# Kernel optimization log

Hardware: AMD Instinct MI355X
Metric: run time of the kernel (lower is better)

Reference implementation:

```python
import jax, jax.numpy as jnp
from jax import lax
import numpy as np

D_MODEL = 1024
BATCH = 8
SEQ = 2048
DEPTH = 4
DEC_BATCH = 128
DEC_SEQ = 8
PAST_LEN = 16384

N_MIXERS = 2
EXPAND = 2
D_INNER = EXPAND * D_MODEL
HEAD_DIM = 64
N_HEADS = D_INNER // HEAD_DIM
N_GROUPS = 8
HEADS_PER_GROUP = N_HEADS // N_GROUPS
D_STATE = 128
CONV_WIDTH = 4
CONV_DIM = D_INNER + 2 * N_GROUPS * D_STATE
D_IN_PROJ = 2 * D_INNER + 2 * N_GROUPS * D_STATE + N_HEADS
CHUNK = 128
POOL_WIDTH = EXPAND * D_MODEL
POOL_WINDOWS = (2, 4, 8, 16)
N_POOL_GROUPS = len(POOL_WINDOWS)
POOL_GROUP_DIM = POOL_WIDTH // N_POOL_GROUPS
POOL_STATE = max(POOL_WINDOWS) - 1
N_SSD_LAYERS = (DEPTH + 1) // 2
N_POOL_LAYERS = DEPTH // 2
EPS = 1e-6


def rmsnorm(x, g):
    xf = x.astype(jnp.float32)
    return xf * lax.rsqrt(jnp.mean(xf * xf, axis=-1, keepdims=True) + EPS) * g.astype(jnp.float32)


def ssd_scan(x, dt, A, B, C, h0):
    b, L, H, P = x.shape
    T = min(CHUNK, L)
    nc = L // T
    G, R, N = N_GROUPS, HEADS_PER_GROUP, D_STATE
    x = x.reshape(b, nc, T, G, R, P)
    dt = dt.reshape(b, nc, T, G, R)
    B = B.reshape(b, nc, T, G, N)
    C = C.reshape(b, nc, T, G, N)
    acum = jnp.cumsum(dt * A.reshape(G, R), axis=2)
    seg = acum[:, :, :, None] - acum[:, :, None, :]
    mask = jnp.tril(jnp.ones((T, T), dtype=bool))[:, :, None, None]
    decay = jnp.where(mask, jnp.exp(jnp.where(mask, seg, 0.0)), 0.0)
    CB = jnp.einsum('bctgn,bcsgn->bctsg', C, B)
    xdt = x * dt[..., None]
    y_intra = jnp.einsum('bctsgr,bcsgrp->bctgrp', CB[..., None] * decay, xdt)
    decay_end = jnp.exp(acum[:, :, -1:] - acum)
    chunk_states = jnp.einsum('bctgn,bctgr,bctgrp->bcgrpn', B, decay_end, xdt)
    chunk_decay = jnp.exp(acum[:, :, -1])

    def step(h, inp):
        s, d = inp
        return d[..., None, None] * h + s, h

    h_final, h_prev = lax.scan(step, h0.reshape(b, G, R, P, N),
                               (jnp.moveaxis(chunk_states, 1, 0), jnp.moveaxis(chunk_decay, 1, 0)))
    h_prev = jnp.moveaxis(h_prev, 0, 1)
    y_inter = jnp.einsum('bctgn,bctgr,bcgrpn->bctgrp', C, jnp.exp(acum), h_prev)
    y = (y_intra + y_inter).reshape(b, L, H, P)
    return y, h_final.reshape(b, H, P, N)


def ssd_branch(h, conv_prev, ssm_prev, w_in, conv_w, conv_b, dt_bias, a_log, d_skip, norm_g, w_out):
    b, L, _ = h.shape
    zxbcdt = h @ w_in
    z = zxbcdt[..., :D_INNER]
    xbc = zxbcdt[..., D_INNER:D_INNER + CONV_DIM].astype(jnp.float32)
    dt_raw = zxbcdt[..., D_INNER + CONV_DIM:].astype(jnp.float32)
    xp = jnp.concatenate([conv_prev.astype(jnp.float32), xbc], axis=1)
    conv = conv_b.astype(jnp.float32) + sum(xp[:, k:k + L] * conv_w[k].astype(jnp.float32)
                                            for k in range(CONV_WIDTH))
    new_conv = xp[:, -(CONV_WIDTH - 1):]
    xbc_act = jax.nn.silu(conv)
    xs = xbc_act[..., :D_INNER].reshape(b, L, N_HEADS, HEAD_DIM)
    Bm = xbc_act[..., D_INNER:D_INNER + N_GROUPS * D_STATE].reshape(b, L, N_GROUPS, D_STATE)
    Cm = xbc_act[..., D_INNER + N_GROUPS * D_STATE:].reshape(b, L, N_GROUPS, D_STATE)
    dt = jax.nn.softplus(dt_raw + dt_bias.astype(jnp.float32))
    A = -jnp.exp(a_log.astype(jnp.float32))
    y, new_ssm = ssd_scan(xs, dt, A, Bm, Cm, ssm_prev.astype(jnp.float32))
    y = (y + d_skip.astype(jnp.float32)[:, None] * xs).reshape(b, L, D_INNER)
    gated = (y * jax.nn.silu(z.astype(jnp.float32))).reshape(b, L, N_GROUPS, D_INNER // N_GROUPS)
    gated = gated * lax.rsqrt(jnp.mean(gated * gated, axis=-1, keepdims=True) + EPS)
    gated = gated.reshape(b, L, D_INNER) * norm_g.astype(jnp.float32)
    return gated.astype(h.dtype) @ w_out, new_conv, new_ssm


def pool_branch(h, pool_prev, start_pos, w_in, w_group, ch_scale, w_out):
    b, L, _ = h.shape
    uz = h @ w_in
    u = uz[..., :POOL_WIDTH].astype(jnp.float32)
    z = uz[..., POOL_WIDTH:].astype(jnp.float32)
    up = jnp.concatenate([pool_prev.astype(jnp.float32), u], axis=1)
    cs = jnp.concatenate([jnp.zeros((b, 1, POOL_WIDTH), jnp.float32), jnp.cumsum(up, axis=1)], axis=1)
    off = POOL_STATE + 1
    pos = start_pos + jnp.arange(L)
    groups = []
    for g, w in enumerate(POOL_WINDOWS):
        sl = slice(g * POOL_GROUP_DIM, (g + 1) * POOL_GROUP_DIM)
        win_sum = cs[:, off:off + L, sl] - cs[:, off - w:off - w + L, sl]
        cnt = jnp.minimum(w, pos + 1).astype(jnp.float32)[None, :, None]
        groups.append(win_sum / cnt - u[..., sl])
    pooled = jnp.stack(groups, axis=2)
    mixed = jnp.einsum('blgc,gcd->blgd', pooled, w_group.astype(jnp.float32)).reshape(b, L, POOL_WIDTH)
    mixed = mixed * ch_scale.astype(jnp.float32) * jax.nn.silu(z)
    return mixed.astype(h.dtype) @ w_out, up[:, -POOL_STATE:]


def trunk(x, c, start_pos, ssm_in, conv_in, pool_in, ada_w, ada_b, norm_g,
          ssd_w_in, ssd_conv_w, ssd_conv_b, ssd_dt_bias, ssd_a_log, ssd_d, ssd_norm_g, ssd_w_out,
          pool_w_in, pool_w_group, pool_scale, pool_w_out, final_norm_g):
    new_ssm, new_conv, new_pool = [], [], []
    sc = jax.nn.silu(c.astype(jnp.float32))
    for i in range(DEPTH):
        mod = sc @ ada_w[i].astype(jnp.float32) + ada_b[i].astype(jnp.float32)
        shift, scale, gate = jnp.split(mod, 3, axis=-1)
        hn = (rmsnorm(x, norm_g[i]) * (1.0 + scale[:, None]) + shift[:, None]).astype(x.dtype)
        j = i // N_MIXERS
        if i % N_MIXERS == 0:
            out, cv, st = ssd_branch(hn, conv_in[j], ssm_in[j], ssd_w_in[j], ssd_conv_w[j], ssd_conv_b[j],
                                     ssd_dt_bias[j], ssd_a_log[j], ssd_d[j], ssd_norm_g[j], ssd_w_out[j])
            new_conv.append(cv)
            new_ssm.append(st)
        else:
            out, ps = pool_branch(hn, pool_in[j], start_pos, pool_w_in[j], pool_w_group[j],
                                  pool_scale[j], pool_w_out[j])
            new_pool.append(ps)
        x = (x.astype(jnp.float32) + (1.0 + gate[:, None]) * out.astype(jnp.float32)).astype(x.dtype)
    y = rmsnorm(x, final_norm_g).astype(x.dtype)
    return y, jnp.stack(new_ssm), jnp.stack(new_conv), jnp.stack(new_pool)


def setup_inputs(seed: int = 0) -> dict:
    key = jax.random.key(seed)
    ks = jax.random.split(key, 24)
    nrm = lambda k, shape, s: jax.random.normal(k, shape, jnp.float32) * s
    dt0 = jnp.exp(jax.random.uniform(ks[10], (N_SSD_LAYERS, N_HEADS), jnp.float32,
                                     np.log(1e-3), np.log(1e-1)))
    return {
        "x_prompt": nrm(ks[0], (BATCH, SEQ, D_MODEL), 1.0),
        "x_sample": nrm(ks[1], (DEC_BATCH, DEC_SEQ, D_MODEL), 1.0),
        "state_ssm": nrm(ks[2], (N_SSD_LAYERS, DEC_BATCH, N_HEADS, HEAD_DIM, D_STATE), 0.1),
        "state_conv": nrm(ks[3], (N_SSD_LAYERS, DEC_BATCH, CONV_WIDTH - 1, CONV_DIM), 1.0),
        "state_pool": nrm(ks[4], (N_POOL_LAYERS, DEC_BATCH, POOL_STATE, POOL_WIDTH), 1.0),
        "c_prompt": nrm(ks[5], (BATCH, D_MODEL), 1.0),
        "c_sample": nrm(ks[6], (DEC_BATCH, D_MODEL), 1.0),
        "ada_w": nrm(ks[7], (DEPTH, D_MODEL, 3 * D_MODEL), 0.1 * D_MODEL ** -0.5),
        "ada_b": nrm(ks[8], (DEPTH, 3 * D_MODEL), 0.02),
        "norm_g": 1.0 + nrm(ks[9], (DEPTH, D_MODEL), 0.02),
        "ssd_w_in": nrm(ks[11], (N_SSD_LAYERS, D_MODEL, D_IN_PROJ), D_MODEL ** -0.5),
        "ssd_conv_w": nrm(ks[12], (N_SSD_LAYERS, CONV_WIDTH, CONV_DIM), CONV_WIDTH ** -0.5),
        "ssd_conv_b": nrm(ks[13], (N_SSD_LAYERS, CONV_DIM), 0.02),
        "ssd_dt_bias": dt0 + jnp.log(-jnp.expm1(-dt0)),
        "ssd_a_log": jnp.log(jax.random.uniform(ks[14], (N_SSD_LAYERS, N_HEADS), jnp.float32, 1.0, 16.0)),
        "ssd_d": 1.0 + nrm(ks[15], (N_SSD_LAYERS, N_HEADS), 0.02),
        "ssd_norm_g": 1.0 + nrm(ks[16], (N_SSD_LAYERS, D_INNER), 0.02),
        "ssd_w_out": nrm(ks[17], (N_SSD_LAYERS, D_INNER, D_MODEL), D_INNER ** -0.5),
        "pool_w_in": nrm(ks[18], (N_POOL_LAYERS, D_MODEL, 2 * POOL_WIDTH), D_MODEL ** -0.5),
        "pool_w_group": nrm(ks[19], (N_POOL_LAYERS, N_POOL_GROUPS, POOL_GROUP_DIM, POOL_GROUP_DIM), POOL_GROUP_DIM ** -0.5),
        "pool_scale": 1.0 + nrm(ks[20], (N_POOL_LAYERS, POOL_WIDTH), 0.1),
        "pool_w_out": nrm(ks[21], (N_POOL_LAYERS, POOL_WIDTH, D_MODEL), POOL_WIDTH ** -0.5),
        "final_norm_g": 1.0 + nrm(ks[22], (D_MODEL,), 0.02),
    }


def reference(x_prompt, x_sample, state_ssm, state_conv, state_pool, c_prompt, c_sample,
              ada_w, ada_b, norm_g, ssd_w_in, ssd_conv_w, ssd_conv_b, ssd_dt_bias, ssd_a_log, ssd_d,
              ssd_norm_g, ssd_w_out, pool_w_in, pool_w_group, pool_scale, pool_w_out, final_norm_g):
    weights = (ada_w, ada_b, norm_g, ssd_w_in, ssd_conv_w, ssd_conv_b, ssd_dt_bias, ssd_a_log, ssd_d,
               ssd_norm_g, ssd_w_out, pool_w_in, pool_w_group, pool_scale, pool_w_out, final_norm_g)
    b = x_prompt.shape[0]
    ssm0 = jnp.zeros((N_SSD_LAYERS, b, N_HEADS, HEAD_DIM, D_STATE), jnp.float32)
    conv0 = jnp.zeros((N_SSD_LAYERS, b, CONV_WIDTH - 1, CONV_DIM), jnp.float32)
    pool0 = jnp.zeros((N_POOL_LAYERS, b, POOL_STATE, POOL_WIDTH), jnp.float32)
    y_prompt, ssm_p, conv_p, pool_p = trunk(x_prompt, c_prompt, 0, ssm0, conv0, pool0, *weights)
    y_sample, ssm_s, conv_s, pool_s = trunk(x_sample, c_sample, PAST_LEN, state_ssm, state_conv,
                                            state_pool, *weights)
    return (y_prompt, y_sample, ssm_p, conv_p, pool_p, ssm_s, conv_s, pool_s)
```

## Files before the change

kernel.hip:

```cpp
#include <hip/hip_runtime.h>
#include <hip/hip_cooperative_groups.h>
#include <cstdio>
namespace cg = cooperative_groups;

#ifndef REP_PROMPT
#define REP_PROMPT 1
#endif
#define LAS __attribute__((address_space(3)))
typedef unsigned short bf16_t;
typedef short bf16x8 __attribute__((ext_vector_type(8)));
typedef float f32x4 __attribute__((ext_vector_type(4)));
typedef float f32x16 __attribute__((ext_vector_type(16)));
typedef unsigned u32x4 __attribute__((ext_vector_type(4)));
typedef unsigned u32x2 __attribute__((ext_vector_type(2)));
typedef float f32x2 __attribute__((ext_vector_type(2)));

constexpr int MP = 16384, MT = 17408, DM = 1024;
constexpr int ZXW = 6144;
constexpr size_t O_SSM_P = 17825792, O_CONV_P = 22020096, O_POOL_P = 22216704, O_SSM_S = 22708224, O_CONV_S = 89817088, O_POOL_S = 92962816;

constexpr size_t WS_WT_SSD_IN = 0;
constexpr size_t WS_WT_SSD_OUT = WS_WT_SSD_IN + 2ull * 6400 * 1024 * 2;
constexpr size_t WS_WT_POOL_IN = WS_WT_SSD_OUT + 2ull * 1024 * 2048 * 2;
constexpr size_t WS_WT_POOL_G = WS_WT_POOL_IN + 2ull * 4096 * 1024 * 2;
constexpr size_t WS_WT_POOL_OUT = WS_WT_POOL_G + 2ull * 2048 * 512 * 2;
constexpr size_t WS_WT_ADA = WS_WT_POOL_OUT + 2ull * 1024 * 2048 * 2;
constexpr size_t WS_AC = WS_WT_ADA + 12288ull * 1024 * 2;
constexpr size_t WS_SHIFTA = WS_AC + 256ull * 1024 * 2;
constexpr size_t WS_MOD = WS_SHIFTA + 4ull * 256 * 1024 * 2;
constexpr size_t WS_SB = WS_MOD + 136ull * 12288 * 4;
constexpr size_t WS_APRIME = WS_SB + 4ull * 136 * 6400 * 4;
constexpr size_t WS_SSQ = WS_APRIME + 17408ull * 1024 * 2;
constexpr size_t WS_XW = WS_SSQ + 17408ull * 16 * 4;
constexpr size_t WS_ZX = WS_XW + 17408ull * 1024 * 4;
constexpr size_t WS_DTRAW = WS_ZX + 17408ull * 6144 * 2;
constexpr size_t WS_YG = WS_DTRAW + 17408ull * 32 * 4;
constexpr size_t WS_A2 = WS_YG + 17408ull * 2048 * 2;
constexpr size_t WS_BAR = WS_A2 + 17408ull * 2048 * 2;
constexpr size_t WS_END = WS_BAR + 16384;

constexpr int LDS_XB = 149760;
constexpr int LDS_BYTES = 149776;

struct WJob { const float* src; long long doff; int K, N, tiles_n, tile_begin; };
struct WTab { WJob wj[20]; int wtiles; int pad0; };
constexpr int NWJ = 20;
struct Params {
    const float* in[23];
    float* out;
    unsigned char* ws;
};

__device__ __forceinline__ unsigned cvt_pk_bf16(float lo, float hi) { unsigned r; asm("v_cvt_pk_bf16_f32 %0, %1, %2" : "=v"(r) : "v"(lo), "v"(hi)); return r; }
__device__ __forceinline__ float bf_lo(unsigned u) { return __uint_as_float(u << 16); }
__device__ __forceinline__ float bf_hi(unsigned u) { return __uint_as_float(u & 0xffff0000u); }
__device__ __forceinline__ float bf2f(bf16_t b) { return __uint_as_float(((unsigned)b) << 16); }
__device__ __forceinline__ float silu_f(float v) { return v * __builtin_amdgcn_rcpf(1.f + __expf(-v)); }
__device__ __forceinline__ f32x2 silu2(f32x2 v) { const f32x2 e = v * (-1.44269504f); f32x2 d; d.x = __builtin_amdgcn_exp2f(e.x); d.y = __builtin_amdgcn_exp2f(e.y); d = d + 1.f; f32x2 r; r.x = __builtin_amdgcn_rcpf(d.x); r.y = __builtin_amdgcn_rcpf(d.y); return v * r; }
__device__ __forceinline__ float softplus_f(float v) { return v > 20.f ? v : log1pf(__expf(v)); }
__device__ __forceinline__ int otid() { int t = threadIdx.x; asm volatile("" : "+v"(t)); return t; }
__device__ __forceinline__ int row_b(int r) { return r < MP ? (r >> 11) : 8 + ((r - MP) >> 3); }
__device__ __forceinline__ u32x4 pack8(f32x4 a, f32x4 b) { u32x4 r; r.x = cvt_pk_bf16(a.x, a.y); r.y = cvt_pk_bf16(a.z, a.w); r.z = cvt_pk_bf16(b.x, b.y); r.w = cvt_pk_bf16(b.z, b.w); return r; }

namespace pg8 {
constexpr int BM = 256, BK = 64, HALF = 128, HTB = HALF * BK * 2, STAGE_BYTES = 8 * HTB, NXCD = 8, WGM = 8;
__device__ __forceinline__ int lds_byte(int r, int c) { const int st = (r >> 4) * 2 + (c >> 5), rr = r & 15, cc = c & 31, ob = rr * 64 + cc * 2; return st * 1024 + (ob ^ (((ob >> 9) & 1) << 5)); }
__device__ __forceinline__ void stage_rc(int b, int& R, int& C) { const int st = b / 1024, sb = b % 1024, swz = sb ^ (((sb >> 9) & 1) << 5); R = (st >> 1) * 16 + swz / 64; C = (st & 1) * 32 + (swz % 64) / 2; }
__device__ __forceinline__ int perm32(int rho) { const int n = rho >> 4, i = rho & 15; return 8 * (i >> 2) + 4 * n + (i & 3); }

struct Unit { int pm, pn, q; const char* A; const char* B; };

__device__ __forceinline__ void static_unit(int L, int nM, int nN, int& pm, int& pn) {
    const int nwg = nM * nN;
    int wgid = L; { const int q = nwg / NXCD, r = nwg % NXCD, xcd = wgid % NXCD, off = wgid / NXCD; wgid = (xcd < r ? xcd * (q + 1) : r * (q + 1) + (xcd - r) * q) + off; }
    const int nig = WGM * nN, gid = wgid / nig, fm = gid * WGM, gsz = (nM - fm) < WGM ? (nM - fm) : WGM;
    pm = fm + ((wgid % nig) % gsz); pn = (wgid % nig) / gsz;
}
struct MainSched {
    int nM, nN, nwg, G, c, lda, ldb, K, gsh, single;
    const char* A; const char* Bt;
    __device__ void init(int M, int N, int K_, int lda_, int ldb_, const void* A_, const void* Bt_, int gsh_, int single_ = 0) {
        nM = M / BM; nN = N / BM; nwg = nM * nN; G = (int)gridDim.x; c = (int)blockIdx.x; lda = lda_; ldb = ldb_; K = K_; A = (const char*)A_; Bt = (const char*)Bt_; gsh = gsh_; single = single_;
    }
    __device__ bool next(int i, Unit& u) const {
        if (single) { if (i > 0 || c >= 16) return false; u.pm = 64 + (c >> 2); u.pn = c & 3; }
        else { const long L = (long)i * G + c; if (L >= nwg) return false; static_unit((int)L, nM, nN, u.pm, u.pn); }
        u.q = 0;
        u.A = A + ((size_t)u.pm * BM * lda + (size_t)(u.pn >> gsh) * 512) * 2;
        u.B = Bt + (size_t)u.pn * BM * ldb * 2;
        return true;
    }
    __device__ __forceinline__ void a_ready(const Unit&) const {}
};
struct InSched {
    int nN, nP, E, nskip, c, r0, cnt, lda, ldb, K;
    const char* A; const char* Bt; unsigned* tail; unsigned* tmo;
    __device__ void init(int N, const void* A_, const void* Bt_, unsigned* tail_, unsigned* tmo_) {
        nN = N / BM; nP = 64 * nN; c = (int)blockIdx.x; lda = 1024; ldb = 1024; K = 1024; A = (const char*)A_; Bt = (const char*)Bt_; tail = tail_; tmo = tmo_;
        nskip = tail_ != nullptr ? 32 : 0; E = nskip + 4 * nN; r0 = (tail_ != nullptr && c < 16) ? 2 : 0;
        const int tot = (nP - c + 255) / 256; cnt = tot - r0 > 0 ? tot - r0 : 0;
    }
    __device__ bool next(int i, Unit& u) const {
        if (i < cnt) static_unit((i + r0) * 256 + c, 64, nN, u.pm, u.pn);
        else {
            if (c < 16) return false;
            const int e = 255 - c + 240 * (i - cnt); if (e >= E) return false;
            if (e < nskip) static_unit(e < 16 ? e : 256 + (e - 16), 64, nN, u.pm, u.pn);
            else { const int sidx = e - nskip; u.pm = 64 + sidx / nN; u.pn = sidx - (sidx / nN) * nN; }
        }
        u.q = 0;
        u.A = A + (size_t)u.pm * BM * 1024 * 2; u.B = Bt + (size_t)u.pn * BM * 1024 * 2;
        return true;
    }
    __device__ __forceinline__ void a_ready(const Unit& u) const {
        if (tail == nullptr || u.pm < 64) return;
        if (threadIdx.x < 64) {
            unsigned polls = 0;
            while ((unsigned)__builtin_amdgcn_readfirstlane(__hip_atomic_load(tail, __ATOMIC_RELAXED, __HIP_MEMORY_SCOPE_AGENT)) < 16u) {
                __builtin_amdgcn_s_sleep(2);
                if ((++polls & 255u) == 0u) { if (__builtin_amdgcn_readfirstlane(__hip_atomic_load(tmo, __ATOMIC_RELAXED, __HIP_MEMORY_SCOPE_AGENT)) != 0u) break; if (polls > (1u << 22)) { if (threadIdx.x == 0) atomicAdd(tmo, 1u); break; } }
            }
            __builtin_amdgcn_fence(__ATOMIC_ACQUIRE, "agent");
            asm volatile("s_waitcnt vmcnt(0)" ::: "memory");
        }
        asm volatile("" ::: "memory"); __builtin_amdgcn_s_barrier(); asm volatile("" ::: "memory");
    }
};
struct SmallSched {
    int mode, G, c, lda, ldb, K;
    const char* A0; const char* ada; const char* ssd_in; const char* pool_in;
    __device__ bool next(int i, Unit& u) const {
        const long L = (long)i * G + c;
        u.pm = 0;
        if (mode == 0) { if (L >= 48) return false; u.pn = (int)L; u.q = 0; u.A = A0; u.B = ada + (size_t)u.pn * BM * 1024 * 2; return true; }
        if (L >= 82) return false;
        int l = (int)L, q, pn;
        if (l < 25) { q = 0; pn = l; } else if (l < 41) { q = 1; pn = l - 25; } else if (l < 66) { q = 2; pn = l - 41; } else { q = 3; pn = l - 66; }
        u.q = q; u.pn = pn; u.A = A0 + (size_t)q * 256 * 1024 * 2;
        u.B = ((q & 1) ? pool_in + (size_t)(q >> 1) * 4096 * 1024 * 2 : ssd_in + (size_t)(q >> 1) * 6400 * 1024 * 2) + (size_t)pn * BM * 1024 * 2;
        return true;
    }
    __device__ __forceinline__ void a_ready(const Unit&) const {}
};

template <class Epi, class Sched>
__device__ __forceinline__ void gemm_phase(LAS unsigned char* lds, const Sched& S, const Epi& E) {
    const int tid = otid(), wid = __builtin_amdgcn_readfirstlane(tid >> 6), lane = tid & 63, wr = wid >> 2, wc = wid & 3, fr = lane & 15, fq = lane >> 4;
    const int K = S.K, nt = K / BK;
    unsigned voffA[2], voffB[2];
#pragma unroll
    for (int i = 0; i < 2; ++i) { int R, C; stage_rc(tid * 16 + i * 8192, R, C); const int Rb = Epi::PERM ? ((R & ~31) + perm32(R & 31)) : R;
        voffA[i] = (unsigned)(R * S.lda + C) * 2u; voffB[i] = (unsigned)(Rb * S.ldb + C) * 2u; }
    const size_t kstep = (size_t)(BK * 2);
    const size_t hstepA = (size_t)HALF * S.lda * 2, hstepB = (size_t)HALF * S.ldb * 2;
    const unsigned ldsw = (unsigned)wid * 1024u;
    const int aoff = lds_byte(wr * 64 + fr, fq * 8), boff = lds_byte(wc * 32 + fr, fq * 8);
#define PG8_SA(b, h) (((b) * 2 + (h)) * HTB)
#define PG8_SB(b, h) ((4 + (b) * 2 + (h)) * HTB)
#define PG8_STAGE(bufoff, gbase, voff) do { _Pragma("unroll") for (int _i = 0; _i < 2; ++_i) \
        __builtin_amdgcn_global_load_lds((const unsigned*)((const char*)(gbase) + (voff)[_i]), (LAS unsigned*)(lds + (bufoff) + ldsw + _i * 8192), 16, 0, 0); } while (0)
#define PG8_LDA(dst, b, h) do { _Pragma("unroll") for (int m = 0; m < 4; ++m) _Pragma("unroll") for (int k = 0; k < 2; ++k) dst[m][k] = *(const LAS bf16x8*)(lds + PG8_SA(b, h) + aoff + m * 2048 + k * 1024); } while (0)
#define PG8_LDB(dst, b, h) do { _Pragma("unroll") for (int n = 0; n < 2; ++n) _Pragma("unroll") for (int k = 0; k < 2; ++k) dst[n][k] = *(const LAS bf16x8*)(lds + PG8_SB(b, h) + boff + n * 2048 + k * 1024); } while (0)
#define PG8_MMA(ai, bj, At, Bt) do { __builtin_amdgcn_s_setprio(1); _Pragma("unroll") for (int m = 0; m < 4; ++m) _Pragma("unroll") for (int n = 0; n < 2; ++n) _Pragma("unroll") for (int k = 0; k < 2; ++k) \
        acc[ai][bj][m][n] = __builtin_amdgcn_mfma_f32_16x16x32_bf16(Bt[n][k], At[m][k], acc[ai][bj][m][n], 0, 0, 0); __builtin_amdgcn_s_setprio(0); } while (0)
#define PG8_WAIT_V(n) asm volatile("s_waitcnt vmcnt(" #n ")" ::: "memory")
#define PG8_WAIT_L(n) asm volatile("s_waitcnt lgkmcnt(" #n ")" ::: "memory")
#define PG8_BAR __builtin_amdgcn_s_barrier()
#define PG8_SCHED __builtin_amdgcn_sched_barrier(0)
    Unit cur, nxt; int ui = 0;
    if (!S.next(0, cur)) return;
    f32x4 acc[2][2][4][2];
#pragma unroll
// ... 40 lines not shown
        }
        E(acc, cur, wr, wc, fr, fq);
        if (!has_next) break;
#pragma unroll
        for (int a = 0; a < 2; ++a)
#pragma unroll
            for (int b = 0; b < 2; ++b)
#pragma unroll
                for (int m = 0; m < 4; ++m)
#pragma unroll
                    for (int n = 0; n < 2; ++n) acc[a][b][m][n] = (f32x4){0.f, 0.f, 0.f, 0.f};
        cur = nxt; cA = nA; cB = nB; ++ui;
    }
    PG8_WAIT_V(0);
    if (wr == 0) PG8_BAR;
    PG8_BAR;
#undef PG8_SA
#undef PG8_SB
#undef PG8_STAGE
#undef PG8_LDA
#undef PG8_LDB
#undef PG8_MMA
#undef PG8_WAIT_V
#undef PG8_WAIT_L
#undef PG8_BAR
#undef PG8_SCHED
}
}
using pg8::Unit;

struct EpiIn {
    static constexpr bool PERM = true;
    const float* ssq; const float* sb; bf16_t* out; int ldo, nbf; float* dtraw;
    template <bool UNI>
    __device__ __forceinline__ void body(const f32x4 (&acc)[2][2][4][2], const Unit& u, int wr, int wc, int fr, int fq) const {
        const int row0 = u.pm * 256 + wr * 64 + fr, colt = u.pn * 256 + wc * 32 + 8 * fq;
        f32x4 ub[2][2];
        if (UNI) {
            const float* sbr = sb + (size_t)(u.pm >> 3) * 6400;
#pragma unroll
            for (int bj = 0; bj < 2; ++bj) { const int c = colt + bj * 128; if (c < nbf + 32) { ub[bj][0] = *(const f32x4*)(sbr + c); ub[bj][1] = *(const f32x4*)(sbr + c + 4); } }
        }
        float rsv[2][4];
#pragma unroll
        for (int ai = 0; ai < 2; ++ai)
#pragma unroll
            for (int m = 0; m < 4; ++m) rsv[ai][m] = ssq[row0 + ai * 128 + m * 16];
#pragma unroll
        for (int ai = 0; ai < 2; ++ai) {
            f32x4 nb[4][2][2];
            if (!UNI) {
#pragma unroll
                for (int m = 0; m < 4; ++m) {
                    const float* sbr = sb + (size_t)row_b(row0 + ai * 128 + m * 16) * 6400;
#pragma unroll
                    for (int bj = 0; bj < 2; ++bj) { const int c = colt + bj * 128; if (c < nbf + 32) { nb[m][bj][0] = *(const f32x4*)(sbr + c); nb[m][bj][1] = *(const f32x4*)(sbr + c + 4); } }
                }
            }
#pragma unroll
            for (int m = 0; m < 4; ++m) {
                const int r = row0 + ai * 128 + m * 16;
                const float rstd = rsqrtf(rsv[ai][m] * (1.f / 1024.f) + 1e-6f);
#pragma unroll
                for (int bj = 0; bj < 2; ++bj) {
                    const int c = colt + bj * 128;
                    if (c < nbf + 32) {
                        f32x4 b0, b1;
                        if (UNI) { b0 = ub[bj][0]; b1 = ub[bj][1]; } else { b0 = nb[m][bj][0]; b1 = nb[m][bj][1]; }
                        const f32x4 v0 = acc[ai][bj][m][0] * rstd + b0, v1 = acc[ai][bj][m][1] * rstd + b1;
                        if (c < nbf) *(u32x4*)(out + (size_t)r * ldo + c) = pack8(v0, v1);
                        else if (dtraw != nullptr) { float* dp = dtraw + (size_t)r * 32 + (c - nbf); *(f32x4*)dp = v0; *(f32x4*)(dp + 4) = v1; }
                    }
                }
            }
        }
    }
    __device__ __forceinline__ void operator()(const f32x4 (&acc)[2][2][4][2], const Unit& u, int wr, int wc, int fr, int fq) const {
        asm volatile("" : "+v"(fr), "+v"(fq));
        if (u.pm < 64) body<true>(acc, u, wr, wc, fr, fq); else body<false>(acc, u, wr, wc, fr, fq);
    }
};
struct EpiOut {
    static constexpr bool PERM = true;
    bf16_t* xw; const float* modl; const float* ng_next; bf16_t* aprime; float* ssq;
    template <bool UNI>
    __device__ __forceinline__ void body(const f32x4 (&acc)[2][2][4][2], const Unit& u, int wr, int wc, int fr, int fq) const {
        const int row0 = u.pm * 256 + wr * 64 + fr, colt = u.pn * 256 + wc * 32 + 8 * fq;
        const bool has_next = ng_next != nullptr;
        f32x4 ug[2][2], us[2][2], uw[2][2];
#pragma unroll
        for (int bj = 0; bj < 2; ++bj) {
            const int c = colt + bj * 128;
            if (has_next) { uw[bj][0] = *(const f32x4*)(ng_next + c); uw[bj][1] = *(const f32x4*)(ng_next + c + 4); }
            if (UNI) {
                const float* mb = modl + (size_t)(u.pm >> 3) * 12288;
                ug[bj][0] = *(const f32x4*)(mb + 2048 + c) + 1.f; ug[bj][1] = *(const f32x4*)(mb + 2048 + c + 4) + 1.f;
                if (has_next) { us[bj][0] = (*(const f32x4*)(mb + 4096 + c) + 1.f) * uw[bj][0]; us[bj][1] = (*(const f32x4*)(mb + 4096 + c + 4) + 1.f) * uw[bj][1]; }
            }
        }
#pragma unroll
        for (int aim = 0; aim < 4; ++aim) {
            const int ai = aim >> 1, mp = aim & 1;
            u32x4 xv[2][2];
#pragma unroll
            for (int mm = 0; mm < 2; ++mm)
#pragma unroll
                for (int bj = 0; bj < 2; ++bj) xv[mm][bj] = *(const u32x4*)(xw + (size_t)(row0 + ai * 128 + (mp * 2 + mm) * 16) * DM + colt + bj * 128);
#pragma unroll
            for (int mm = 0; mm < 2; ++mm) {
                const int m = mp * 2 + mm;
                const int r = row0 + ai * 128 + m * 16;
                const float* mb = modl + (size_t)row_b(r) * 12288;
                float ss = 0.f;
#pragma unroll
                for (int bj = 0; bj < 2; ++bj) {
                    const int c = colt + bj * 128;
                    f32x4 g0, g1;
                    if (UNI) { g0 = ug[bj][0]; g1 = ug[bj][1]; } else { g0 = *(const f32x4*)(mb + 2048 + c) + 1.f; g1 = *(const f32x4*)(mb + 2048 + c + 4) + 1.f; }
                    const u32x4 xo = xv[mm][bj];
                    const f32x4 x0 = {bf_lo(xo.x), bf_hi(xo.x), bf_lo(xo.y), bf_hi(xo.y)}, x1 = {bf_lo(xo.z), bf_hi(xo.z), bf_lo(xo.w), bf_hi(xo.w)};
                    const f32x4 n0 = x0 + g0 * acc[ai][bj][m][0], n1 = x1 + g1 * acc[ai][bj][m][1];
                    *(u32x4*)(xw + (size_t)r * DM + c) = pack8(n0, n1);
                    ss += (n0.x * n0.x + n0.y * n0.y) + (n0.z * n0.z + n0.w * n0.w) + (n1.x * n1.x + n1.y * n1.y) + (n1.z * n1.z + n1.w * n1.w);
                    if (has_next) {
                        f32x4 s0, s1;
                        if (UNI) { s0 = us[bj][0]; s1 = us[bj][1]; } else { s0 = (*(const f32x4*)(mb + 4096 + c) + 1.f) * uw[bj][0]; s1 = (*(const f32x4*)(mb + 4096 + c + 4) + 1.f) * uw[bj][1]; }
                        *(u32x4*)(aprime + (size_t)r * DM + c) = pack8(n0 * s0, n1 * s1);
                    }
                }
                ss += __shfl_xor(ss, 16); ss += __shfl_xor(ss, 32);
                if (fq == 0) atomicAdd(ssq + r, ss);
            }
        }
    }
    __device__ __forceinline__ void operator()(const f32x4 (&acc)[2][2][4][2], const Unit& u, int wr, int wc, int fr, int fq) const {
        asm volatile("" : "+v"(fr), "+v"(fq));
        if (u.pm < 64) body<true>(acc, u, wr, wc, fr, fq); else body<false>(acc, u, wr, wc, fr, fq);
    }
};
struct EpiGrp {
    static constexpr bool PERM = true;
    const bf16_t* uz; const float* chs; bf16_t* out;
    __device__ __forceinline__ void operator()(const f32x4 (&acc)[2][2][4][2], const Unit& u, int wr, int wc, int fr, int fq) const {
        asm volatile("" : "+v"(fr), "+v"(fq));
        const int row0 = u.pm * 256 + wr * 64 + fr, colt = u.pn * 256 + wc * 32 + 8 * fq;
        f32x4 cs[2][2];
#pragma unroll
        for (int bj = 0; bj < 2; ++bj) { cs[bj][0] = *(const f32x4*)(chs + colt + bj * 128); cs[bj][1] = *(const f32x4*)(chs + colt + bj * 128 + 4); }
#pragma unroll
        for (int ai = 0; ai < 2; ++ai) {
            u32x4 zz[4][2];
#pragma unroll
            for (int m = 0; m < 4; ++m)
#pragma unroll
                for (int bj = 0; bj < 2; ++bj) zz[m][bj] = *(const u32x4*)(uz + (size_t)(row0 + ai * 128 + m * 16) * 4096 + 2048 + colt + bj * 128);
#pragma unroll
            for (int m = 0; m < 4; ++m) {
                const int r = row0 + ai * 128 + m * 16;
#pragma unroll
                for (int bj = 0; bj < 2; ++bj) {
                    const int c = colt + bj * 128;
                    const u32x4 z = zz[m][bj];
                    const f32x2 a = silu2((f32x2){bf_lo(z.x), bf_hi(z.x)}), b = silu2((f32x2){bf_lo(z.y), bf_hi(z.y)}), cc = silu2((f32x2){bf_lo(z.z), bf_hi(z.z)}), d = silu2((f32x2){bf_lo(z.w), bf_hi(z.w)});
                    const f32x4 z0 = {a.x, a.y, b.x, b.y}, z1 = {cc.x, cc.y, d.x, d.y};
                    *(u32x4*)(out + (size_t)r * 2048 + c) = pack8(acc[ai][bj][m][0] * cs[bj][0] * z0, acc[ai][bj][m][1] * cs[bj][1] * z1);
                }
            }
        }
    }
};
struct EpiSmall {
    static constexpr bool PERM = true;
    int mode; float* mod; const float* ada_b; bf16_t* shiftA; float* sb;
    __device__ __forceinline__ void operator()(const f32x4 (&acc)[2][2][4][2], const Unit& u, int wr, int wc, int fr, int fq) const {
        asm volatile("" : "+v"(fr), "+v"(fq));
        const int row0 = wr * 64 + fr, colt = u.pn * 256 + wc * 32 + 8 * fq;
#pragma unroll
        for (int ai = 0; ai < 2; ++ai)
#pragma unroll
            for (int m = 0; m < 4; ++m) {
                const int r = row0 + ai * 128 + m * 16;
                if (r < 136) {
#pragma unroll
                    for (int bj = 0; bj < 2; ++bj) {
                        const int c = colt + bj * 128;
                        if (mode == 0) {
                            const f32x4 v0 = acc[ai][bj][m][0] + *(const f32x4*)(ada_b + c), v1 = acc[ai][bj][m][1] + *(const f32x4*)(ada_b + c + 4);
                            *(f32x4*)(mod + (size_t)r * 12288 + c) = v0; *(f32x4*)(mod + (size_t)r * 12288 + c + 4) = v1;
                            const int li = c / 3072, cc = c - li * 3072;
                            if (cc < 1024) *(u32x4*)(shiftA + ((size_t)li * 256 + r) * 1024 + cc) = pack8(v0, v1);
                        } else {
                            float* sp = sb + ((size_t)u.q * 136 + r) * 6400 + c;
                            *(f32x4*)sp = acc[ai][bj][m][0]; *(f32x4*)(sp + 4) = acc[ai][bj][m][1];
                        }
                    }
                }
            }
    }
};

__device__ void phase_prep0(const Params& p, const WTab& wt, LAS unsigned char* lds, int tile_lo, int tile_hi, int blk0, bool misc) {
    if ((int)blockIdx.x < blk0) return;
    LAS float* tl = (LAS float*)lds;
    const int tid = otid();
    for (int tile = tile_lo + ((int)blockIdx.x - blk0); tile < tile_hi; tile += (int)gridDim.x - blk0) {
        int j = 0;
#pragma unroll 1
        for (int q = 1; q < NWJ; ++q) if (tile >= wt.wj[q].tile_begin) j = q;
        const WJob job = wt.wj[j];
        bf16_t* jdst = (bf16_t*)(p.ws + job.doff);
        const int lt = tile - job.tile_begin, tk = lt / job.tiles_n, tn = lt - tk * job.tiles_n, k0 = tk * 64, n0 = tn * 64;
        {
            const int kk = tid >> 3, nn = (tid & 7) * 8;
            f32x4 a = (f32x4){0.f, 0.f, 0.f, 0.f}, b = a;
            if (n0 + nn < job.N) { const __attribute__((address_space(1))) f32x4* sp = (const __attribute__((address_space(1))) f32x4*)(job.src + (size_t)(k0 + kk) * job.N + n0 + nn); a = sp[0]; b = sp[1]; }
            LAS float* d = tl + kk * 65 + nn;
            d[0] = a.x; d[1] = a.y; d[2] = a.z; d[3] = a.w; d[4] = b.x; d[5] = b.y; d[6] = b.z; d[7] = b.w;
        }
        __syncthreads();
        {
            const int n = tid >> 3, k8 = (tid & 7) * 8;
            const LAS float* s = tl + k8 * 65 + n;
            u32x4 o; o.x = cvt_pk_bf16(s[0], s[65]); o.y = cvt_pk_bf16(s[130], s[195]); o.z = cvt_pk_bf16(s[260], s[325]); o.w = cvt_pk_bf16(s[390], s[455]);
            *(u32x4*)(jdst + (size_t)(n0 + n) * job.K + k0 + k8) = o;
        }
        __syncthreads();
    }
    if (!misc) return;
    bf16_t* ac = (bf16_t*)(p.ws + WS_AC);
    const int gt = blockIdx.x * 512 + tid, nth = gridDim.x * 512;
    for (int i = gt; i < 256 * 1024 / 8; i += nth) {
        const int r = i >> 7, c = (i & 127) * 8;
        u32x4 o = (u32x4){0u, 0u, 0u, 0u};
        if (r < 136) {
            const float* cp = r < 8 ? p.in[5] + (size_t)r * 1024 + c : p.in[6] + (size_t)(r - 8) * 1024 + c;
            const f32x4 a = *(const f32x4*)cp, b = *(const f32x4*)(cp + 4);
            o.x = cvt_pk_bf16(silu_f(a.x), silu_f(a.y)); o.y = cvt_pk_bf16(silu_f(a.z), silu_f(a.w)); o.z = cvt_pk_bf16(silu_f(b.x), silu_f(b.y)); o.w = cvt_pk_bf16(silu_f(b.z), silu_f(b.w));
        }
        *(u32x4*)(ac + (size_t)i * 8) = o;
    }
    { u32x4* sq = (u32x4*)(p.ws + WS_SSQ + 17408ull * 4); for (int i = gt; i < 4 * 17408 / 4; i += nth) sq[i] = (u32x4){0u, 0u, 0u, 0u}; }
    u32x4* sh = (u32x4*)(p.ws + WS_SHIFTA);
    for (int i = gt; i < 4 * 256 * 1024 / 8; i += nth) sh[i] = (u32x4){0u, 0u, 0u, 0u};
}

__device__ void phase_xprep(const Params& p, int blk0) {
    if ((int)blockIdx.x < blk0) return;
    const int tid_ = otid(), lane = tid_ & 63, wv = ((int)blockIdx.x - blk0) * 8 + (tid_ >> 6), nw = ((int)gridDim.x - blk0) * 8;
    const float* mod = (const float*)(p.ws + WS_MOD);
    bf16_t* ap = (bf16_t*)(p.ws + WS_APRIME);
    bf16_t* xwb = (bf16_t*)(p.ws + WS_XW);
    float* ssq = (float*)(p.ws + WS_SSQ);
    const float* ng = p.in[9];
    for (int r0 = wv * 2; r0 < MT; r0 += nw * 2) {
        f32x4 x[2][4];
#pragma unroll
        for (int h = 0; h < 2; ++h) {
            const int r = r0 + h;
            const float* xr = r < MP ? p.in[0] + (size_t)r * DM : p.in[1] + (size_t)(r - MP) * DM;
#pragma unroll
            for (int q = 0; q < 4; ++q) x[h][q] = *(const f32x4*)(xr + q * 256 + lane * 4);
        }
#pragma unroll
        for (int h = 0; h < 2; ++h) {
            const int r = r0 + h;
            const float* mb = mod + (size_t)row_b(r) * 12288 + 1024;
            float ss = 0.f;
#pragma unroll
            for (int q = 0; q < 4; ++q) {
                const int c = q * 256 + lane * 4;
                const f32x4 xv = x[h][q], sv = *(const f32x4*)(mb + c), g = *(const f32x4*)(ng + c);
                ss += (xv.x * xv.x + xv.y * xv.y) + (xv.z * xv.z + xv.w * xv.w);
                const f32x4 a = xv * g * (sv + 1.f);
                u32x2 o; o.x = cvt_pk_bf16(a.x, a.y); o.y = cvt_pk_bf16(a.z, a.w);
                *(u32x2*)(ap + (size_t)r * DM + c) = o;
                u32x2 ox; ox.x = cvt_pk_bf16(xv.x, xv.y); ox.y = cvt_pk_bf16(xv.z, xv.w);
                *(u32x2*)(xwb + (size_t)r * DM + c) = ox;
            }
#pragma unroll
            for (int o = 1; o < 64; o <<= 1) ss += __shfl_xor(ss, o);
            if (lane == 0) ssq[r] = ss;
        }
    }
}

__device__ void phase_final(const Params& p, int r_begin, int r_end, int blk0) {
    if ((int)blockIdx.x < blk0) return;
    const int tid_ = otid(), lane = tid_ & 63, wv = ((int)blockIdx.x - blk0) * 8 + (tid_ >> 6), nw = ((int)gridDim.x - blk0) * 8;
    const bf16_t* xw = (const bf16_t*)(p.ws + WS_XW);
    const float* ssq = (const float*)(p.ws + WS_SSQ) + 4 * 17408;
    const float* fg = p.in[22];
    for (int r0 = r_begin + wv * 2; r0 < r_end; r0 += nw * 2) {
        f32x4 x[2][4];
#pragma unroll
        for (int h = 0; h < 2; ++h)
#pragma unroll
            for (int q = 0; q < 4; ++q) { const u32x2 v = *(const u32x2*)(xw + (size_t)(r0 + h) * DM + q * 256 + lane * 4); x[h][q] = (f32x4){bf_lo(v.x), bf_hi(v.x), bf_lo(v.y), bf_hi(v.y)}; }
#pragma unroll
        for (int h = 0; h < 2; ++h) {
            const int r = r0 + h;
            const float rstd = rsqrtf(ssq[r] * (1.f / 1024.f) + 1e-6f);
#pragma unroll
            for (int q = 0; q < 4; ++q) {
                const int c = q * 256 + lane * 4;
                const f32x4 g = *(const f32x4*)(fg + c);
                *(f32x4*)(p.out + (size_t)r * DM + c) = x[h][q] * rstd * g;
            }
        }
    }
}

__device__ void phase_ssdnorm(const Params& p, int j) {
    const int tid_ = otid(), lane = tid_ & 63, wv = blockIdx.x * 8 + (tid_ >> 6), nw = gridDim.x * 8;
    const bf16_t* yg = (const bf16_t*)(p.ws + WS_YG);
    bf16_t* a2 = (bf16_t*)(p.ws + WS_A2);
    const float* ng = p.in[16] + (size_t)j * 2048;
    for (int r0 = wv * 2; r0 < MT; r0 += nw * 2) {
        u32x4 vv[2][4];
#pragma unroll
        for (int h = 0; h < 2; ++h)
#pragma unroll
            for (int q = 0; q < 4; ++q) vv[h][q] = *(const u32x4*)(yg + (size_t)(r0 + h) * 2048 + q * 512 + lane * 8);
#pragma unroll
        for (int h = 0; h < 2; ++h)
#pragma unroll
            for (int q = 0; q < 4; ++q) {
                const int c = q * 512 + lane * 8;
                const u32x4 v = vv[h][q];
                f32x4 a, b;
                a.x = bf_lo(v.x); a.y = bf_hi(v.x); a.z = bf_lo(v.y); a.w = bf_hi(v.y); b.x = bf_lo(v.z); b.y = bf_hi(v.z); b.z = bf_lo(v.w); b.w = bf_hi(v.w);
                float ss = (a.x * a.x + a.y * a.y) + (a.z * a.z + a.w * a.w) + (b.x * b.x + b.y * b.y) + (b.z * b.z + b.w * b.w);
#pragma unroll
                for (int o = 1; o < 32; o <<= 1) ss += __shfl_xor(ss, o);
                const float rstd = rsqrtf(ss * (1.f / 256.f) + 1e-6f);
                const f32x4 g0 = *(const f32x4*)(ng + c), g1 = *(const f32x4*)(ng + c + 4);
                *(u32x4*)(a2 + (size_t)(r0 + h) * 2048 + c) = pack8(a * rstd * g0, b * rstd * g1);
            }
    }
}

__device__ void phase_pool(const Params& p, int j) {
    const bf16_t* uz = (const bf16_t*)(p.ws + WS_ZX);
    bf16_t* pooled = (bf16_t*)(p.ws + WS_YG);
    const int gt = blockIdx.x * 512 + otid(), nth = gridDim.x * 512;
    for (int u = gt; u < 131072 + 32768; u += nth) {
        int cv, row0, t0, R; const float* prev = nullptr; bool prompt;
        if (u < 131072) { cv = u & 255; const int run = (u >> 8) & 63, b = u >> 14; row0 = b * 2048; t0 = run * 32; R = 32; prompt = true; }
        else { const int v = u - 131072; cv = v & 255; const int b = v >> 8; row0 = MP + b * 8; t0 = 0; R = 8; prompt = false; prev = p.in[4] + ((size_t)(j * 128 + b) * 15) * 2048; }
        const int c = cv * 8, w = 2 << (c >> 9);
        float s[8];
#pragma unroll
        for (int i = 0; i < 8; ++i) s[i] = 0.f;
        auto getu = [&](int tt, float (&o)[8]) {
            if (tt >= 0) {
                const u32x4 v = *(const u32x4*)(uz + (size_t)(row0 + tt) * 4096 + c);
                o[0] = bf_lo(v.x); o[1] = bf_hi(v.x); o[2] = bf_lo(v.y); o[3] = bf_hi(v.y); o[4] = bf_lo(v.z); o[5] = bf_hi(v.z); o[6] = bf_lo(v.w); o[7] = bf_hi(v.w);
            } else if (!prompt) {
                const float* pp = prev + (size_t)(15 + tt) * 2048 + c;
                const f32x4 a = *(const f32x4*)pp, b = *(const f32x4*)(pp + 4);
                o[0] = a.x; o[1] = a.y; o[2] = a.z; o[3] = a.w; o[4] = b.x; o[5] = b.y; o[6] = b.z; o[7] = b.w;
            } else {
#pragma unroll
                for (int i = 0; i < 8; ++i) o[i] = 0.f;
            }
        };
        for (int i = 1; i < w; ++i) {
            float o[8]; getu(t0 - i, o);
#pragma unroll
            for (int k = 0; k < 8; ++k) s[k] += o[k];
        }
        for (int tb = t0; tb < t0 + R; tb += 4) {
            float cur[4][8], old[4][8];
#pragma unroll
            for (int k = 0; k < 4; ++k) { getu(tb + k, cur[k]); getu(tb + k - w + 1, old[k]); }
#pragma unroll
            for (int k = 0; k < 4; ++k) {
                const int t = tb + k;
                const float inv = 1.f / (float)(prompt ? min(w, t + 1) : w);
                f32x4 a, b;
#pragma unroll
                for (int i = 0; i < 8; ++i) s[i] += cur[k][i];
                a.x = s[0] * inv - cur[k][0]; a.y = s[1] * inv - cur[k][1]; a.z = s[2] * inv - cur[k][2]; a.w = s[3] * inv - cur[k][3];
                b.x = s[4] * inv - cur[k][4]; b.y = s[5] * inv - cur[k][5]; b.z = s[6] * inv - cur[k][6]; b.w = s[7] * inv - cur[k][7];
                *(u32x4*)(pooled + (size_t)(row0 + t) * 2048 + c) = pack8(a, b);
// ... 446 lines not shown
#define REP_PREP0 1
#endif
#ifndef REP_SMALL
#define REP_SMALL 1
#endif
#ifndef REP_GGRP
#define REP_GGRP 1
#endif
#ifndef REP_GGRP
#define REP_GGRP 1
#endif
#ifndef REP_SYNC
#define REP_SYNC 1
#endif
#ifndef REP_SCAN
#define REP_SCAN 1
#endif
#ifndef REP_GIN
#define REP_GIN 1
#endif
#ifndef REP_GOUT
#define REP_GOUT 1
#endif
#ifndef REP_ELEM
#define REP_ELEM 1
#endif
#define GSYNC() do { for (int _r = 0; _r < REP_SYNC; ++_r) xcd_barrier(xb); } while (0)
__global__ __launch_bounds__(512, 2) void hybrid_fwd(const float* i0, const float* i1, const float* i2, const float* i3, const float* i4, const float* i5, const float* i6, const float* i7,
        const float* i8, const float* i9, const float* i10, const float* i11, const float* i12, const float* i13, const float* i14, const float* i15, const float* i16, const float* i17,
        const float* i18, const float* i19, const float* i20, const float* i21, const float* i22, float* outp, unsigned char* wsp, WTab wt) {
    Params p;
    p.in[0] = i0; p.in[1] = i1; p.in[2] = i2; p.in[3] = i3; p.in[4] = i4; p.in[5] = i5; p.in[6] = i6; p.in[7] = i7; p.in[8] = i8; p.in[9] = i9; p.in[10] = i10; p.in[11] = i11;
    p.in[12] = i12; p.in[13] = i13; p.in[14] = i14; p.in[15] = i15; p.in[16] = i16; p.in[17] = i17; p.in[18] = i18; p.in[19] = i19; p.in[20] = i20; p.in[21] = i21; p.in[22] = i22;
    p.out = outp; p.ws = wsp;
    extern __shared__ __attribute__((aligned(16))) unsigned char smem[];
    LAS unsigned char* lds = (LAS unsigned char*)smem;
    cg::grid_group grid = cg::this_grid();
    unsigned char* ws = p.ws;
    volatile LAS unsigned* xst = (volatile LAS unsigned*)(lds + LDS_XB);
    if (threadIdx.x == 0) { xst[0] = 0u; xst[1] = 0u; }
    __syncthreads();
    const XcdBarrier xb = xcd_barrier_post((unsigned*)(ws + WS_BAR), xst);

    phase_prep0(p, wt, lds, 0, wt.wj[8].tile_begin, 0, true);
    if (wt.wtiles < 0) grid.sync();
    xcd_barrier(xb);
#pragma unroll 1
    for (int mode_ = 0; mode_ < 2 * REP_SMALL; ++mode_) {
        const int mode = mode_ % 2;
        pg8::SmallSched S; S.mode = mode; S.G = (int)gridDim.x; S.c = (int)blockIdx.x; S.lda = 1024; S.ldb = 1024; S.K = 1024;
        S.A0 = (const char*)(ws + (mode == 0 ? WS_AC : WS_SHIFTA)); S.ada = (const char*)(ws + WS_WT_ADA); S.ssd_in = (const char*)(ws + WS_WT_SSD_IN); S.pool_in = (const char*)(ws + WS_WT_POOL_IN);
        EpiSmall E; E.mode = mode; E.mod = (float*)(ws + WS_MOD); E.ada_b = p.in[8]; E.shiftA = (bf16_t*)(ws + WS_SHIFTA); E.sb = (float*)(ws + WS_SB);
#ifndef NO_GSMALL
        pg8::gemm_phase<EpiSmall, pg8::SmallSched>(lds, S, E);
#endif
        if (mode == 0) phase_prep0(p, wt, lds, wt.wj[8].tile_begin, wt.wtiles, 48, false);
        else phase_xprep(p, 82);
        GSYNC();
    }
    unsigned* tailw = (unsigned*)(ws + WS_BAR) + 3584;
    unsigned* tmow = (unsigned*)(ws + WS_BAR) + XB_TMO;
#pragma unroll 1
    for (int layer = 0; layer < 4; ++layer) {
        const int j = layer >> 1; const bool ssd = (layer & 1) == 0;
        {
            pg8::InSched S;
            S.init(ssd ? 6400 : 4096, ws + WS_APRIME, ssd ? ws + WS_WT_SSD_IN + (size_t)j * 6400 * 1024 * 2 : ws + WS_WT_POOL_IN + (size_t)j * 4096 * 1024 * 2, layer > 0 ? tailw + 64 * (layer - 1) : nullptr, tmow);
            EpiIn E; E.ssq = (const float*)(ws + WS_SSQ) + (size_t)layer * 17408; E.sb = (const float*)(ws + WS_SB) + (size_t)layer * 136 * 6400; E.out = (bf16_t*)(ws + WS_ZX);
            E.ldo = ssd ? ZXW : 4096; E.nbf = ssd ? ZXW : 4096; E.dtraw = ssd ? (float*)(ws + WS_DTRAW) : nullptr;
            for (int rep = 0; rep < REP_GIN; ++rep) pg8::gemm_phase<EpiIn, pg8::InSched>(lds, S, E);
        }
        GSYNC();
        if (ssd) { for (int rep = 0; rep < REP_SCAN; ++rep) phase_scan(p, j, lds); } else { for (int rep = 0; rep < REP_ELEM; ++rep) phase_pool(p, j); }
        GSYNC();
        if (ssd) { for (int rep = 0; rep < REP_ELEM; ++rep) phase_ssdnorm(p, j); }
        else {
            pg8::MainSched S; S.init(MT, 2048, 512, 2048, 512, ws + WS_YG, ws + WS_WT_POOL_G + (size_t)j * 2048 * 512 * 2, 1);
            EpiGrp E; E.uz = (const bf16_t*)(ws + WS_ZX); E.chs = p.in[20] + (size_t)j * 2048; E.out = (bf16_t*)(ws + WS_A2);
            for (int rep = 0; rep < REP_GGRP; ++rep) pg8::gemm_phase<EpiGrp, pg8::MainSched>(lds, S, E);
        }
        GSYNC();
#pragma unroll 1
        for (int part = 0; part < 2; ++part) {
            pg8::MainSched S; S.init(part == 0 ? MP : MT, 1024, 2048, 2048, 2048, ws + WS_A2, ssd ? ws + WS_WT_SSD_OUT + (size_t)j * 1024 * 2048 * 2 : ws + WS_WT_POOL_OUT + (size_t)j * 1024 * 2048 * 2, 30, part);
            EpiOut E; E.xw = (bf16_t*)(ws + WS_XW);
            E.modl = (const float*)(ws + WS_MOD) + (size_t)layer * 3072; E.ng_next = layer < 3 ? p.in[9] + (size_t)(layer + 1) * 1024 : nullptr;
            E.aprime = (bf16_t*)(ws + WS_APRIME); E.ssq = (float*)(ws + WS_SSQ) + (size_t)(layer + 1) * 17408;
            pg8::gemm_phase<EpiOut, pg8::MainSched>(lds, S, E);
            if (part == 0) GSYNC();
        }
        if (blockIdx.x < 16) {
            asm volatile("s_waitcnt vmcnt(0)" ::: "memory");
            __syncthreads();
            if (threadIdx.x == 0) { __builtin_amdgcn_fence(__ATOMIC_RELEASE, "agent"); asm volatile("s_waitcnt vmcnt(0)" ::: "memory"); __hip_atomic_fetch_add(tailw + 64 * layer, 1u, __ATOMIC_RELAXED, __HIP_MEMORY_SCOPE_AGENT); }
        }
    }
    phase_final(p, 0, MP, 16);
    GSYNC();
    phase_final(p, MP, MT, 0);
}

extern "C" void kernel_launch(void* const* d_in, const int* in_sizes, int n_in, void* d_out, int out_size, void* d_ws, size_t ws_size, hipStream_t stream) {
    static int grid = 0;
    if (grid == 0) {
        if (n_in != 23 || ws_size < WS_END) { fprintf(stderr, "kernel_launch: unexpected n_in %d or ws_size %zu (need %zu)\n", n_in, ws_size, (size_t)WS_END); grid = -1; return; }
        int dev = 0, cus = 0, per_cu = 0;
        hipGetDevice(&dev);
        hipDeviceGetAttribute(&cus, hipDeviceAttributeMultiprocessorCount, dev);
        if (hipFuncSetAttribute((const void*)hybrid_fwd, hipFuncAttributeMaxDynamicSharedMemorySize, LDS_BYTES) != hipSuccess) { fprintf(stderr, "kernel_launch: hipFuncSetAttribute failed\n"); grid = -1; return; }
        if (hipOccupancyMaxActiveBlocksPerMultiprocessor(&per_cu, (const void*)hybrid_fwd, 512, LDS_BYTES) != hipSuccess || per_cu < 1) { fprintf(stderr, "kernel_launch: occupancy query gave %d\n", per_cu); (void)hipGetLastError(); per_cu = 1; }
        if (cus < 256) { fprintf(stderr, "kernel_launch: needs a 256-CU device (got %d CUs)\n", cus); grid = -1; return; }
        grid = 256;
    }
    if (grid < 0) return;
    WTab wt{};
    unsigned char* ws = (unsigned char*)d_ws;
    int nj = 0, tb = 0;
    auto add = [&](int srci, long long soff, size_t dst_off, int K, int N, int Npad) {
        WJob& w = wt.wj[nj++]; w.src = (const float*)d_in[srci] + soff; w.doff = (long long)dst_off; w.K = K; w.N = N; w.tiles_n = Npad / 64; w.tile_begin = tb; tb += (K / 64) * (Npad / 64);
    };
    for (int i = 0; i < 4; ++i) add(7, (long long)i * 1024 * 3072, WS_WT_ADA + (size_t)i * 3072 * 1024 * 2, 1024, 3072, 3072);
    for (int j = 0; j < 2; ++j) add(10, (long long)j * 1024 * 6176, WS_WT_SSD_IN + (size_t)j * 6400 * 1024 * 2, 1024, 6176, 6400);
    for (int j = 0; j < 2; ++j) add(18, (long long)j * 1024 * 4096, WS_WT_POOL_IN + (size_t)j * 4096 * 1024 * 2, 1024, 4096, 4096);
    for (int j = 0; j < 2; ++j) add(17, (long long)j * 2048 * 1024, WS_WT_SSD_OUT + (size_t)j * 1024 * 2048 * 2, 2048, 1024, 1024);
    for (int j = 0; j < 2; ++j) add(21, (long long)j * 2048 * 1024, WS_WT_POOL_OUT + (size_t)j * 1024 * 2048 * 2, 2048, 1024, 1024);
    for (int q = 0; q < 8; ++q) add(19, (long long)q * 512 * 512, WS_WT_POOL_G + (size_t)q * 512 * 512 * 2, 512, 512, 512);
    wt.wtiles = tb;
    if (hipMemsetAsync(ws + WS_BAR, 0, 16384, stream) != hipSuccess) { fprintf(stderr, "kernel_launch: memset of the barrier words failed\n"); return; }
    const float* ip[23]; for (int i = 0; i < 23; ++i) ip[i] = (const float*)d_in[i];
    float* outp = (float*)d_out;
    void* args[26];
    for (int i = 0; i < 23; ++i) args[i] = (void*)&ip[i];
    args[23] = (void*)&outp; args[24] = (void*)&ws; args[25] = (void*)&wt;
    hipError_t e = hipLaunchCooperativeKernel((const void*)hybrid_fwd, dim3(grid), dim3(512), args, LDS_BYTES, stream);
    if (e != hipSuccess) fprintf(stderr, "cooperative launch failed: %s (grid %d)\n", hipGetErrorString(e), grid);
}
```

Before: 2.253 ms.

## Split-K the last layer's sample out-projection tail across 32 blocks

In the final layer, the decode-token (sample) part of the output projection previously ran on 16 blocks with full K. It now splits K in two across 32 blocks, which write fp32 partials to a new workspace buffer. The final-norm phase for sample rows sums the two partials, applies the gated residual, and recomputes the sum of squares. The aim is to shorten the serial tail at the end of the persistent kernel. The cost is extra fp32 partial traffic, and 16 fewer blocks take part in the prompt final-norm phase.

After: 2.235 ms. About the same (-0.8%).

```diff
diff --git a/kernel.hip b/kernel.hip
--- a/kernel.hip
+++ b/kernel.hip
@@ -37,7 +37,8 @@
 constexpr size_t WS_YG = WS_DTRAW + 17408ull * 32 * 4;
 constexpr size_t WS_A2 = WS_YG + 17408ull * 2048 * 2;
 constexpr size_t WS_BAR = WS_A2 + 17408ull * 2048 * 2;
-constexpr size_t WS_END = WS_BAR + 16384;
+constexpr size_t WS_PART = WS_BAR + 16384;
+constexpr size_t WS_END = WS_PART + 2ull * 1024 * 1024 * 4;
 
 constexpr int LDS_XB = 149760;
 constexpr int LDS_BYTES = 149776;
@@ -83,11 +84,13 @@
         nM = M / BM; nN = N / BM; nwg = nM * nN; G = (int)gridDim.x; c = (int)blockIdx.x; lda = lda_; ldb = ldb_; K = K_; A = (const char*)A_; Bt = (const char*)Bt_; gsh = gsh_; single = single_;
     }
     __device__ bool next(int i, Unit& u) const {
-        if (single) { if (i > 0 || c >= 16) return false; u.pm = 64 + (c >> 2); u.pn = c & 3; }
+        int koff = 0;
+        if (single == 1) { if (i > 0 || c >= 16) return false; u.pm = 64 + (c >> 2); u.pn = c & 3; }
+        else if (single == 2) { if (i > 0 || c >= 32) return false; u.pm = 64 + (c >> 3); u.pn = (c >> 1) & 3; koff = (c & 1) * K; }
         else { const long L = (long)i * G + c; if (L >= nwg) return false; static_unit((int)L, nM, nN, u.pm, u.pn); }
-        u.q = 0;
-        u.A = A + ((size_t)u.pm * BM * lda + (size_t)(u.pn >> gsh) * 512) * 2;
-        u.B = Bt + (size_t)u.pn * BM * ldb * 2;
+        u.q = single == 2 ? (c & 1) : 0;
+        u.A = A + ((size_t)u.pm * BM * lda + (size_t)(u.pn >> gsh) * 512 + koff) * 2;
+        u.B = Bt + ((size_t)u.pn * BM * ldb + koff) * 2;
         return true;
     }
     __device__ __forceinline__ void a_ready(const Unit&) const {}
@@ -294,7 +297,7 @@
 };
 struct EpiOut {
     static constexpr bool PERM = true;
-    bf16_t* xw; const float* modl; const float* ng_next; bf16_t* aprime; float* ssq;
+    bf16_t* xw; const float* modl; const float* ng_next; bf16_t* aprime; float* ssq; float* part;
     template <bool UNI>
     __device__ __forceinline__ void body(const f32x4 (&acc)[2][2][4][2], const Unit& u, int wr, int wc, int fr, int fq) const {
         const int row0 = u.pm * 256 + wr * 64 + fr, colt = u.pn * 256 + wc * 32 + 8 * fq;
@@ -347,6 +350,20 @@
     }
     __device__ __forceinline__ void operator()(const f32x4 (&acc)[2][2][4][2], const Unit& u, int wr, int wc, int fr, int fq) const {
         asm volatile("" : "+v"(fr), "+v"(fq));
+        if (part != nullptr) {
+            float* pb = part + (size_t)u.q * 1024 * 1024;
+            const int row0 = (u.pm - 64) * 256 + wr * 64 + fr, colt = u.pn * 256 + wc * 32 + 8 * fq;
+#pragma unroll
+            for (int ai = 0; ai < 2; ++ai)
+#pragma unroll
+                for (int m = 0; m < 4; ++m)
+#pragma unroll
+                    for (int bj = 0; bj < 2; ++bj) {
+                        float* dp = pb + (size_t)(row0 + ai * 128 + m * 16) * 1024 + colt + bj * 128;
+                        *(f32x4*)dp = acc[ai][bj][m][0]; *(f32x4*)(dp + 4) = acc[ai][bj][m][1];
+                    }
+            return;
+        }
         if (u.pm < 64) body<true>(acc, u, wr, wc, fr, fq); else body<false>(acc, u, wr, wc, fr, fq);
     }
 };
@@ -496,7 +513,7 @@
     }
 }
 
-__device__ void phase_final(const Params& p, int r_begin, int r_end, int blk0) {
+__device__ void phase_final(const Params& p, int r_begin, int r_end, int blk0, bool fold) {
     if ((int)blockIdx.x < blk0) return;
     const int tid_ = otid(), lane = tid_ & 63, wv = ((int)blockIdx.x - blk0) * 8 + (tid_ >> 6), nw = ((int)gridDim.x - blk0) * 8;
     const bf16_t* xw = (const bf16_t*)(p.ws + WS_XW);
@@ -511,7 +528,22 @@
 #pragma unroll
         for (int h = 0; h < 2; ++h) {
             const int r = r0 + h;
-            const float rstd = rsqrtf(ssq[r] * (1.f / 1024.f) + 1e-6f);
+            float sq = ssq[r];
+            if (fold) {
+                const float* p0 = (const float*)(p.ws + WS_PART) + (size_t)(r - MP) * 1024, *p1 = p0 + (size_t)1024 * 1024;
+                const float* gt = (const float*)(p.ws + WS_MOD) + (size_t)row_b(r) * 12288 + 3 * 3072 + 2048;
+                sq = 0.f;
+#pragma unroll
+                for (int q = 0; q < 4; ++q) {
+                    const int c = q * 256 + lane * 4;
+                    const f32x4 a = *(const f32x4*)(p0 + c) + *(const f32x4*)(p1 + c), gg = *(const f32x4*)(gt + c) + 1.f;
+                    x[h][q] = x[h][q] + gg * a;
+                    sq += (x[h][q].x * x[h][q].x + x[h][q].y * x[h][q].y) + (x[h][q].z * x[h][q].z + x[h][q].w * x[h][q].w);
+                }
+#pragma unroll
+                for (int o = 1; o < 64; o <<= 1) sq += __shfl_xor(sq, o);
+            }
+            const float rstd = rsqrtf(sq * (1.f / 1024.f) + 1e-6f);
 #pragma unroll
             for (int q = 0; q < 4; ++q) {
                 const int c = q * 256 + lane * 4;
@@ -1124,10 +1156,12 @@
         GSYNC();
 #pragma unroll 1
         for (int part = 0; part < 2; ++part) {
-            pg8::MainSched S; S.init(part == 0 ? MP : MT, 1024, 2048, 2048, 2048, ws + WS_A2, ssd ? ws + WS_WT_SSD_OUT + (size_t)j * 1024 * 2048 * 2 : ws + WS_WT_POOL_OUT + (size_t)j * 1024 * 2048 * 2, 30, part);
+            const bool splitk = (part == 1 && layer == 3);
+            pg8::MainSched S; S.init(part == 0 ? MP : MT, 1024, splitk ? 1024 : 2048, 2048, 2048, ws + WS_A2, ssd ? ws + WS_WT_SSD_OUT + (size_t)j * 1024 * 2048 * 2 : ws + WS_WT_POOL_OUT + (size_t)j * 1024 * 2048 * 2, 30, splitk ? 2 : part);
             EpiOut E; E.xw = (bf16_t*)(ws + WS_XW);
             E.modl = (const float*)(ws + WS_MOD) + (size_t)layer * 3072; E.ng_next = layer < 3 ? p.in[9] + (size_t)(layer + 1) * 1024 : nullptr;
             E.aprime = (bf16_t*)(ws + WS_APRIME); E.ssq = (float*)(ws + WS_SSQ) + (size_t)(layer + 1) * 17408;
+            E.part = splitk ? (float*)(ws + WS_PART) : nullptr;
             pg8::gemm_phase<EpiOut, pg8::MainSched>(lds, S, E);
             if (part == 0) GSYNC();
         }
@@ -1137,9 +1171,9 @@
             if (threadIdx.x == 0) { __builtin_amdgcn_fence(__ATOMIC_RELEASE, "agent"); asm volatile("s_waitcnt vmcnt(0)" ::: "memory"); __hip_atomic_fetch_add(tailw + 64 * layer, 1u, __ATOMIC_RELAXED, __HIP_MEMORY_SCOPE_AGENT); }
         }
     }
-    phase_final(p, 0, MP, 16);
+    phase_final(p, 0, MP, 32, false);
     GSYNC();
-    phase_final(p, MP, MT, 0);
+    phase_final(p, MP, MT, 0, true);
 }
 
 extern "C" void kernel_launch(void* const* d_in, const int* in_sizes, int n_in, void* d_out, int out_size, void* d_ws, size_t ws_size, hipStream_t stream) {
```
